# Kernel optimization log

Hardware: AMD Instinct MI355X
Metric: run time of the kernel (lower is better)

## Reference

```python
"""Hybrid streaming-encoder residual block (1 layer), parallel head groups.

x (BATCH, SEQ, D_MODEL) float32 -> y (BATCH, SEQ, D_MODEL).

Layer:  h = RMSNorm_pre(x)
        [conv-gates B, C, value v, gate z_c | ssm input u, gate z_s] = h @ W_in  (one combined projection)
        conv group : y_c = silu(z_c) * ( B * causal_dwconv3( C * v ) )            (LFM2 / Hymba short conv)
        ssm group  : y_s = silu(z_s) * halfGLU( gelu( Re(C s_t) + D u_t ) )        (S5, ZOH, associative scan)
        y = x + RMSNorm_post( concat(y_c, y_s) @ W_out )                           (sandwich norm)
All mixers are causal in time (stricter than chunk-causal).
"""
import math
import jax, jax.numpy as jnp
from jax import lax

D_MODEL = 2048
BATCH = 2
SEQ = 4096
DEPTH = 1

D_CONV = 1024
CONV_WIDTH = 3
D_SSM = 1024
SSM_GROUP = 16
SSM_GROUPS = D_SSM // SSM_GROUP
SSM_STATE = 64
D_MIX = D_CONV + D_SSM
N_IN = 4 * D_CONV + 2 * D_SSM
DT_MIN = 1e-3
DT_MAX = 1e-1
EPS = 1e-6


def rms_norm(x, g):
    xf = x.astype(jnp.float32)
    y = xf * lax.rsqrt(jnp.mean(xf * xf, axis=-1, keepdims=True) + EPS)
    return (y * g.astype(jnp.float32)).astype(x.dtype)


def causal_dwconv(h, w, b):
    L = h.shape[1]
    hp = jnp.pad(h, ((0, 0), (CONV_WIDTH - 1, 0), (0, 0)))
    out = b[None, None, :]
    for k in range(CONV_WIDTH):
        out = out + w[k][None, None, :] * hp[:, k:k + L, :]
    return out


def _scan_combine(e1, e2):
    a1r, a1i, b1r, b1i = e1
    a2r, a2i, b2r, b2i = e2
    ar = a2r * a1r - a2i * a1i
    ai = a2r * a1i + a2i * a1r
    br = a2r * b1r - a2i * b1i + b2r
    bi = a2r * b1i + a2i * b1r + b2i
    return (ar, ai, br, bi)


def s5_branch(u, a_re, a_im, log_dt, b_re, b_im, c_re, c_im, d_skip, w_glu, b_glu):
    f32 = jnp.float32
    uf = u.astype(f32)
    Bsz, L, _ = uf.shape
    ug = uf.reshape(Bsz, L, SSM_GROUPS, SSM_GROUP)
    lr, li = a_re.astype(f32), a_im.astype(f32)
    dt = jnp.exp(log_dt.astype(f32))[:, None]
    mag = jnp.exp(lr * dt)
    lbr, lbi = mag * jnp.cos(li * dt), mag * jnp.sin(li * dt)
    nr, ni = lbr - 1.0, lbi
    den = lr * lr + li * li
    qr = (nr * lr + ni * li) / den
    qi = (ni * lr - nr * li) / den
    br_, bi_ = b_re.astype(f32), b_im.astype(f32)
    bbr = qr[..., None] * br_ - qi[..., None] * bi_
    bbi = qr[..., None] * bi_ + qi[..., None] * br_
    bu_r = jnp.einsum('blgh,gph->blgp', ug, bbr)
    bu_i = jnp.einsum('blgh,gph->blgp', ug, bbi)
    ar = jnp.broadcast_to(lbr[None, None], bu_r.shape)
    ai = jnp.broadcast_to(lbi[None, None], bu_i.shape)
    _, _, s_r, s_i = lax.associative_scan(_scan_combine, (ar, ai, bu_r, bu_i), axis=1)
    y = (jnp.einsum('ghp,blgp->blgh', c_re.astype(f32), s_r)
         - jnp.einsum('ghp,blgp->blgh', c_im.astype(f32), s_i))
    y = y.reshape(Bsz, L, D_SSM) + d_skip.astype(f32)[None, None, :] * uf
    y = jax.nn.gelu(y)
    y = y * jax.nn.sigmoid(y @ w_glu.astype(f32) + b_glu.astype(f32))
    return y.astype(u.dtype)


def setup_inputs(seed: int = 0) -> dict:
    key = jax.random.key(seed)
    ks = jax.random.split(key, 20)
    f32 = jnp.float32
    x = jax.random.normal(ks[0], (BATCH, SEQ, D_MODEL), f32)
    norm_pre_g = 1.0 + 0.05 * jax.random.normal(ks[1], (D_MODEL,), f32)
    w_in = jax.random.normal(ks[2], (D_MODEL, N_IN), f32) * D_MODEL ** -0.5
    conv_w = jax.random.normal(ks[3], (CONV_WIDTH, D_CONV), f32) * CONV_WIDTH ** -0.5
    conv_b = 0.02 * jax.random.normal(ks[4], (D_CONV,), f32)
    n = jnp.arange(SSM_STATE, dtype=f32)[None, :]
    ssm_a_re = -0.5 + 0.01 * jax.random.normal(ks[5], (SSM_GROUPS, SSM_STATE), f32)
    ssm_a_im = math.pi * n + 0.01 * jax.random.normal(ks[6], (SSM_GROUPS, SSM_STATE), f32)
    ssm_log_dt = jax.random.uniform(ks[7], (SSM_GROUPS,), f32, math.log(DT_MIN), math.log(DT_MAX))
    bs = (2.0 * SSM_GROUP) ** -0.5
    ssm_b_re = jax.random.normal(ks[8], (SSM_GROUPS, SSM_STATE, SSM_GROUP), f32) * bs
    ssm_b_im = jax.random.normal(ks[9], (SSM_GROUPS, SSM_STATE, SSM_GROUP), f32) * bs
    cs = (2.0 * SSM_STATE) ** -0.5
    ssm_c_re = jax.random.normal(ks[10], (SSM_GROUPS, SSM_GROUP, SSM_STATE), f32) * cs
    ssm_c_im = jax.random.normal(ks[11], (SSM_GROUPS, SSM_GROUP, SSM_STATE), f32) * cs
    ssm_d = jax.random.normal(ks[12], (D_SSM,), f32)
    w_glu = jax.random.normal(ks[13], (D_SSM, D_SSM), f32) * D_SSM ** -0.5
    b_glu = 0.02 * jax.random.normal(ks[14], (D_SSM,), f32)
    w_out = jax.random.normal(ks[15], (D_MIX, D_MODEL), f32) * D_MIX ** -0.5
    norm_post_g = 1.0 + 0.05 * jax.random.normal(ks[16], (D_MODEL,), f32)
    return {"x": x, "norm_pre_g": norm_pre_g, "w_in": w_in, "conv_w": conv_w, "conv_b": conv_b,
            "ssm_a_re": ssm_a_re, "ssm_a_im": ssm_a_im, "ssm_log_dt": ssm_log_dt,
            "ssm_b_re": ssm_b_re, "ssm_b_im": ssm_b_im, "ssm_c_re": ssm_c_re, "ssm_c_im": ssm_c_im,
            "ssm_d": ssm_d, "w_glu": w_glu, "b_glu": b_glu, "w_out": w_out, "norm_post_g": norm_post_g}


def reference(x, norm_pre_g, w_in, conv_w, conv_b, ssm_a_re, ssm_a_im, ssm_log_dt,
              ssm_b_re, ssm_b_im, ssm_c_re, ssm_c_im, ssm_d, w_glu, b_glu, w_out, norm_post_g):
    for _ in range(DEPTH):
        h = rms_norm(x, norm_pre_g)
        proj = h @ w_in
        b_gate, c_gate, v, z_conv = jnp.split(proj[..., :4 * D_CONV], 4, axis=-1)
        u, z_ssm = jnp.split(proj[..., 4 * D_CONV:], 2, axis=-1)
        y_conv = b_gate * causal_dwconv(c_gate * v, conv_w, conv_b)
        y_conv = y_conv * jax.nn.silu(z_conv)
        y_ssm = s5_branch(u, ssm_a_re, ssm_a_im, ssm_log_dt, ssm_b_re, ssm_b_im,
                          ssm_c_re, ssm_c_im, ssm_d, w_glu, b_glu)
        y_ssm = y_ssm * jax.nn.silu(z_ssm)
        mix = jnp.concatenate([y_conv, y_ssm], axis=-1)
        x = x + rms_norm(mix @ w_out, norm_post_g)
    return x
```

## Files before the change

kernel.hip:

```cpp
#include <hip/hip_runtime.h>
#include <hip/hip_cooperative_groups.h>
#include <cstdio>
#include <cstdint>
namespace cg = cooperative_groups;
namespace pg8 {
#define PG8_LAS __attribute__((address_space(3)))
typedef unsigned short bf16_t;
typedef short bf16x8 __attribute__((ext_vector_type(8)));
typedef float f32x4 __attribute__((ext_vector_type(4)));
typedef unsigned u32x4 __attribute__((ext_vector_type(4)));
constexpr int BM = 256, BK = 64, HALF = 128, HTB = HALF * BK * 2  , STAGE_BYTES = 8 * HTB, NXCD = 8, WGM = 8;

__host__ __device__ __forceinline__ int lds_byte(int r, int c) { const int st = (r >> 4) * 2 + (c >> 5), rr = r & 15, cc = c & 31, ob = rr * 64 + cc * 2; return st * 1024 + (ob ^ (((ob >> 9) & 1) << 5)); }
__host__ __device__ __forceinline__ void stage_rc(int b, int& R, int& C) { const int st = b / 1024, sb = b % 1024, swz = sb ^ (((sb >> 9) & 1) << 5); R = (st >> 1) * 16 + swz / 64; C = (st & 1) * 32 + (swz % 64) / 2; }
__host__ __device__ __forceinline__ int perm32(int rho) { const int n = rho >> 4, i = rho & 15; return 8 * (i >> 2) + 4 * n + (i & 3); }

struct Unit { int pm, pn; };
struct Gemm { const bf16_t* A; const bf16_t* Bt; int M, N, K; };

struct StaticOrder {
    int nM, nN, nwg, G, c;
    __host__ __device__ void init(int M, int N, int G_, int c_) { nM = M / BM; nN = N / BM; nwg = nM * nN; G = G_; c = c_; }
    __host__ __device__ bool next(int i, Unit& u) const {
        const long L = (long)i * G + c; if (L >= nwg) return false;
        int wgid = (int)L; { const int q = nwg / NXCD, r = nwg % NXCD, xcd = wgid % NXCD, off = wgid / NXCD; wgid = (xcd < r ? xcd * (q + 1) : r * (q + 1) + (xcd - r) * q) + off; }
        const int nig = WGM * nN, gid = wgid / nig, fm = gid * WGM, gsz = (nM - fm) < WGM ? (nM - fm) : WGM;
        u.pm = fm + ((wgid % nig) % gsz); u.pn = (wgid % nig) / gsz; return true;
    }
    __device__ __forceinline__ void a_ready(const Unit&) const {}
    __device__ __forceinline__ void done(const Unit&) const {}
};

__device__ __forceinline__ unsigned cvt_pk_bf16(float lo, float hi) { unsigned r; asm volatile("v_cvt_pk_bf16_f32 %0, %1, %2" : "=v"(r) : "v"(lo), "v"(hi)); return r; }
__device__ __forceinline__ float bf_lo(unsigned w) { return __uint_as_float(w << 16); }
__device__ __forceinline__ float bf_hi(unsigned w) { return __uint_as_float(w & 0xffff0000u); }
__device__ __forceinline__ float sigmoidf_(float v) { return 1.0f / (1.0f + __expf(-v)); }

struct EpiProj {
    static constexpr bool PERM = true, AFTER_DRAIN = false;
    bf16_t* O; int ldc;
    __device__ __forceinline__ void operator()(const f32x4 (&acc)[2][2][4][2], const Unit& u, int wr, int wc, int fr, int fq) const {
        const int row0 = u.pm * BM + wr * 64 + fr; const int col0 = u.pn * BM + wc * 32 + 8 * fq;
#pragma unroll
        for (int ai = 0; ai < 2; ++ai)
#pragma unroll
            for (int m = 0; m < 4; ++m) { bf16_t* rowp = O + (size_t)(row0 + ai * HALF + m * 16) * ldc + col0;
#pragma unroll
                for (int bj = 0; bj < 2; ++bj) { const f32x4 v0 = acc[ai][bj][m][0], v1 = acc[ai][bj][m][1];
                    u32x4 w; w.x = cvt_pk_bf16(v0[0], v0[1]); w.y = cvt_pk_bf16(v0[2], v0[3]); w.z = cvt_pk_bf16(v1[0], v1[1]); w.w = cvt_pk_bf16(v1[2], v1[3]);
                    *(u32x4*)(rowp + bj * HALF) = w; } }
    }
};
struct EpiGlu {
    static constexpr bool PERM = true, AFTER_DRAIN = false;
    const bf16_t* YG; const bf16_t* Z; int ldz; const float* bias; bf16_t* O; int ldo;
    __device__ __forceinline__ void operator()(const f32x4 (&acc)[2][2][4][2], const Unit& u, int wr, int wc, int fr, int fq) const {
        const int row0 = u.pm * BM + wr * 64 + fr; const int col0 = u.pn * BM + wc * 32 + 8 * fq;
        f32x4 bv[2][2];
#pragma unroll
        for (int bj = 0; bj < 2; ++bj)
#pragma unroll
            for (int n = 0; n < 2; ++n) bv[bj][n] = *(const f32x4*)(bias + col0 + bj * HALF + 4 * n);
#pragma unroll
        for (int ai = 0; ai < 2; ++ai)
#pragma unroll
            for (int m = 0; m < 4; ++m) { const size_t row = (size_t)(row0 + ai * HALF + m * 16);
#pragma unroll
                for (int bj = 0; bj < 2; ++bj) { const int c = col0 + bj * HALF;
                    const u32x4 yw = *(const u32x4*)(YG + row * 1024 + c); const u32x4 zw = *(const u32x4*)(Z + row * ldz + c);
                    const f32x4 g0 = acc[ai][bj][m][0] + bv[bj][0], g1 = acc[ai][bj][m][1] + bv[bj][1];
                    float o[8]; const float gg[8] = {g0[0], g0[1], g0[2], g0[3], g1[0], g1[1], g1[2], g1[3]};
                    const unsigned yy[4] = {yw.x, yw.y, yw.z, yw.w}, zz[4] = {zw.x, zw.y, zw.z, zw.w};
#pragma unroll
                    for (int e = 0; e < 4; ++e) { const float y0 = bf_lo(yy[e]), y1 = bf_hi(yy[e]), z0 = bf_lo(zz[e]), z1 = bf_hi(zz[e]);
                        o[2 * e] = y0 * sigmoidf_(gg[2 * e]) * (z0 * sigmoidf_(z0)); o[2 * e + 1] = y1 * sigmoidf_(gg[2 * e + 1]) * (z1 * sigmoidf_(z1)); }
                    u32x4 w; w.x = cvt_pk_bf16(o[0], o[1]); w.y = cvt_pk_bf16(o[2], o[3]); w.z = cvt_pk_bf16(o[4], o[5]); w.w = cvt_pk_bf16(o[6], o[7]);
                    *(u32x4*)(O + row * ldo + c) = w; } }
    }
};
struct EpiOut {
    static constexpr bool PERM = false, AFTER_DRAIN = false;
    float* O; int ldc; float* SSQ;
    __device__ __forceinline__ void operator()(const f32x4 (&acc)[2][2][4][2], const Unit& u, int wr, int wc, int fr, int fq) const {
        const int row0 = u.pm * BM + wr * 64 + fr; const int col0 = u.pn * BM + wc * 32 + 4 * fq;
#pragma unroll
        for (int ai = 0; ai < 2; ++ai)
#pragma unroll
            for (int m = 0; m < 4; ++m) { const size_t row = (size_t)(row0 + ai * HALF + m * 16); float s = 0.f;
#pragma unroll
                for (int bj = 0; bj < 2; ++bj)
#pragma unroll
                    for (int n = 0; n < 2; ++n) { const f32x4 v = acc[ai][bj][m][n]; s += (v[0] * v[0] + v[1] * v[1]) + (v[2] * v[2] + v[3] * v[3]);
                        *(f32x4*)(O + row * ldc + col0 + bj * HALF + n * 16) = v; }
                s += __shfl_xor(s, 16); s += __shfl_xor(s, 32);
                if (fq == 0) SSQ[row * 32 + u.pn * 4 + wc] = s; }
    }
};

template <class Epi, class Sched, bool ALIGN_EPI = false, bool SP2 = false>
__device__ __forceinline__ void gemm_phase(PG8_LAS unsigned char* lds, const Gemm g, const Sched& S, const Epi& E) {
    const int tid = threadIdx.x, wid = __builtin_amdgcn_readfirstlane(tid >> 6), lane = tid & 63, wr = wid >> 2, wc = wid & 3, fr = lane & 15, fq = lane >> 4;
    const int K = g.K, nt = K / BK;
    unsigned voffA[2], voffB[2];
#pragma unroll
    for (int i = 0; i < 2; ++i) { int R, C; stage_rc(tid * 16 + i * 8192, R, C); const int Rb = Epi::PERM ? ((R & ~31) + perm32(R & 31)) : R;
        voffA[i] = (unsigned)(R * K + C) * 2u; voffB[i] = (unsigned)(Rb * K + C) * 2u; }
    const size_t kstep = (size_t)(BK * 2);
    const size_t hstep = (size_t)HALF * K * 2;
    const size_t tstep = 2 * hstep;
    const unsigned ldsw = (unsigned)wid * 1024u;
    const int aoff = lds_byte(wr * 64 + fr, fq * 8), boff = lds_byte(wc * 32 + fr, fq * 8);
#define PG8_SA(b, h) (((b) * 2 + (h)) * HTB)
#define PG8_SB(b, h) ((4 + (b) * 2 + (h)) * HTB)
#define PG8_STAGE(bufoff, gbase, voff) do { _Pragma("unroll") for (int _i = 0; _i < 2; ++_i) \
        __builtin_amdgcn_global_load_lds((const unsigned*)((const char*)(gbase) + (voff)[_i]), (PG8_LAS unsigned*)(lds + (bufoff) + ldsw + _i * 8192), 16, 0, 0); } while (0)
#define PG8_LDA(dst, b, h) do { _Pragma("unroll") for (int m = 0; m < 4; ++m) _Pragma("unroll") for (int k = 0; k < 2; ++k) dst[m][k] = *(const PG8_LAS bf16x8*)(lds + PG8_SA(b, h) + aoff + m * 2048 + k * 1024); } while (0)
#define PG8_LDB(dst, b, h) do { _Pragma("unroll") for (int n = 0; n < 2; ++n) _Pragma("unroll") for (int k = 0; k < 2; ++k) dst[n][k] = *(const PG8_LAS bf16x8*)(lds + PG8_SB(b, h) + boff + n * 2048 + k * 1024); } while (0)
#define PG8_MMA(ai, bj, At, Bt) do { __builtin_amdgcn_s_setprio(1); _Pragma("unroll") for (int m = 0; m < 4; ++m) _Pragma("unroll") for (int n = 0; n < 2; ++n) _Pragma("unroll") for (int k = 0; k < 2; ++k) \
        acc[ai][bj][m][n] = __builtin_amdgcn_mfma_f32_16x16x32_bf16(Bt[n][k], At[m][k], acc[ai][bj][m][n], 0, 0, 0); __builtin_amdgcn_s_setprio(0); } while (0)
#define PG8_WAIT_V(n) asm volatile("s_waitcnt vmcnt(" #n ")" ::: "memory")
#define PG8_WAIT_L(n) asm volatile("s_waitcnt lgkmcnt(" #n ")" ::: "memory")
#define PG8_BAR __builtin_amdgcn_s_barrier()
#define PG8_SCHED __builtin_amdgcn_sched_barrier(0)
    Unit cur, nxt; int ui = 0;
    if (!S.next(0, cur)) return;
    f32x4 acc[2][2][4][2];
#pragma unroll
    for (int a = 0; a < 2; ++a)
#pragma unroll
        for (int b = 0; b < 2; ++b)
#pragma unroll
            for (int m = 0; m < 4; ++m)
#pragma unroll
                for (int n = 0; n < 2; ++n) acc[a][b][m][n] = (f32x4){0.f, 0.f, 0.f, 0.f};
    bf16x8 At[4][2], B0[2][2], B1[2][2];
    const char* cA = (const char*)g.A + (size_t)cur.pm * tstep; const char* cB = (const char*)g.Bt + (size_t)cur.pn * tstep;
    S.a_ready(cur);
    if constexpr (SP2) {
        PG8_STAGE(PG8_SB(0, 0), cB, voffB); PG8_STAGE(PG8_SB(0, 1), cB + hstep, voffB); PG8_STAGE(PG8_SA(0, 0), cA, voffA); PG8_STAGE(PG8_SA(0, 1), cA + hstep, voffA);
        if (wr == 1) PG8_BAR;
        PG8_WAIT_V(2); PG8_BAR;
        PG8_STAGE(PG8_SB(1, 0), cB + kstep, voffB); PG8_STAGE(PG8_SA(1, 0), cA + kstep, voffA); PG8_STAGE(PG8_SB(1, 1), cB + hstep + kstep, voffB);
        PG8_WAIT_V(6); PG8_BAR;
    } else {
        PG8_STAGE(PG8_SB(0, 0), cB, voffB); PG8_STAGE(PG8_SA(0, 0), cA, voffA); PG8_STAGE(PG8_SB(0, 1), cB + hstep, voffB); PG8_STAGE(PG8_SA(0, 1), cA + hstep, voffA);
        if (wr == 1) PG8_BAR;
        PG8_WAIT_V(4); PG8_BAR;
        PG8_STAGE(PG8_SB(1, 0), cB + kstep, voffB); PG8_STAGE(PG8_SA(1, 0), cA + kstep, voffA); PG8_STAGE(PG8_SB(1, 1), cB + hstep + kstep, voffB);
        PG8_WAIT_V(6); PG8_BAR;
    }
    for (;;) {
        const bool has_next = S.next(ui + 1, nxt);
        const char* nA = has_next ? (const char*)g.A + (size_t)nxt.pm * tstep : cA; const char* nB = has_next ? (const char*)g.Bt + (size_t)nxt.pn * tstep : cB;
        for (int t = 0; t < nt; t += 2) {
            const bool last = (t == nt - 2);
            const char* a1 = cA + (size_t)(t + 1) * kstep;
            const char* a2 = last ? nA : cA + (size_t)(t + 2) * kstep; const char* b2 = last ? nB : cB + (size_t)(t + 2) * kstep;
            const char* a3 = a2 + kstep; const char* b3 = b2 + kstep;
            if (last && has_next) S.a_ready(nxt);
            if constexpr (SP2) {
            PG8_LDB(B0, 0, 0); PG8_LDB(B1, 0, 1); PG8_SCHED; PG8_LDA(At, 0, 0); PG8_STAGE(PG8_SA(1, 1), a1 + hstep, voffA);
            PG8_WAIT_V(8); PG8_WAIT_L(0); PG8_BAR; PG8_MMA(0, 0, At, B0); PG8_MMA(0, 1, At, B1); PG8_BAR; PG8_SCHED;
            PG8_LDA(At, 0, 1); PG8_STAGE(PG8_SB(0, 0), b2, voffB); PG8_STAGE(PG8_SB(0, 1), b2 + hstep, voffB); PG8_STAGE(PG8_SA(0, 0), a2, voffA);
            PG8_WAIT_V(8); PG8_WAIT_L(0); PG8_BAR; PG8_MMA(1, 0, At, B0); PG8_MMA(1, 1, At, B1); PG8_BAR; PG8_SCHED;
            PG8_LDB(B0, 1, 0); PG8_LDB(B1, 1, 1); PG8_SCHED; PG8_LDA(At, 1, 0); PG8_STAGE(PG8_SA(0, 1), a2 + hstep, voffA);
            PG8_WAIT_V(8); PG8_WAIT_L(0); PG8_BAR; PG8_MMA(0, 0, At, B0); PG8_MMA(0, 1, At, B1); PG8_BAR; PG8_SCHED;
            PG8_LDA(At, 1, 1); PG8_STAGE(PG8_SB(1, 0), b3, voffB); PG8_STAGE(PG8_SB(1, 1), b3 + hstep, voffB); PG8_STAGE(PG8_SA(1, 0), a3, voffA);
            PG8_WAIT_V(8); PG8_WAIT_L(0); PG8_BAR; PG8_MMA(1, 0, At, B0); PG8_MMA(1, 1, At, B1); PG8_BAR; PG8_SCHED;
            } else {
            PG8_LDB(B0, 0, 0); PG8_SCHED; PG8_LDA(At, 0, 0); PG8_STAGE(PG8_SA(1, 1), a1 + hstep, voffA);
            PG8_WAIT_L(8); PG8_BAR; PG8_WAIT_L(0); PG8_MMA(0, 0, At, B0); PG8_BAR; PG8_SCHED;
            PG8_LDB(B1, 0, 1); PG8_STAGE(PG8_SB(0, 0), b2, voffB);
            PG8_BAR; PG8_WAIT_L(0); PG8_MMA(0, 1, At, B1); PG8_BAR;
            PG8_LDA(At, 0, 1); PG8_STAGE(PG8_SA(0, 0), a2, voffA);
            PG8_BAR; PG8_WAIT_L(0); PG8_MMA(1, 0, At, B0); PG8_BAR; PG8_SCHED;
            PG8_STAGE(PG8_SB(0, 1), b2 + hstep, voffB);
            PG8_WAIT_V(6); PG8_BAR; PG8_MMA(1, 1, At, B1); PG8_BAR;
            PG8_LDB(B0, 1, 0); PG8_SCHED; PG8_LDA(At, 1, 0); PG8_STAGE(PG8_SA(0, 1), a2 + hstep, voffA);
            PG8_WAIT_L(8); PG8_BAR; PG8_WAIT_L(0); PG8_MMA(0, 0, At, B0); PG8_BAR; PG8_SCHED;
            PG8_LDB(B1, 1, 1); PG8_STAGE(PG8_SB(1, 0), b3, voffB);
            PG8_BAR; PG8_WAIT_L(0); PG8_MMA(0, 1, At, B1); PG8_BAR;
            PG8_LDA(At, 1, 1); PG8_STAGE(PG8_SA(1, 0), a3, voffA);
            PG8_BAR; PG8_WAIT_L(0); PG8_MMA(1, 0, At, B0); PG8_BAR; PG8_SCHED;
            PG8_STAGE(PG8_SB(1, 1), b3 + hstep, voffB);
            PG8_WAIT_V(6); PG8_BAR; PG8_MMA(1, 1, At, B1); PG8_BAR;
            }
        }
        if constexpr (ALIGN_EPI) { if (wr == 0) PG8_BAR; }
        if constexpr (!Epi::AFTER_DRAIN) { E(acc, cur, wr, wc, fr, fq); S.done(cur); }
        if (!has_next) break;
#pragma unroll
        for (int a = 0; a < 2; ++a)
#pragma unroll
            for (int b = 0; b < 2; ++b)
#pragma unroll
                for (int m = 0; m < 4; ++m)
#pragma unroll
                    for (int n = 0; n < 2; ++n) acc[a][b][m][n] = (f32x4){0.f, 0.f, 0.f, 0.f};
        cur = nxt; cA = nA; cB = nB; ++ui;
        if constexpr (ALIGN_EPI) { if (wr == 1) PG8_BAR; }
    }
    PG8_WAIT_V(0);
    if constexpr (!ALIGN_EPI) { if (wr == 0) PG8_BAR; }
    PG8_BAR;
    if constexpr (Epi::AFTER_DRAIN) { E.fused(acc, cur, wr, wc, fr, fq, lds, wid, lane); S.done(cur); }
#undef PG8_SA
#undef PG8_SB
#undef PG8_STAGE
#undef PG8_LDA
#undef PG8_LDB
#undef PG8_MMA
#undef PG8_WAIT_V
#undef PG8_WAIT_L
#undef PG8_BAR
#undef PG8_SCHED
}
}
constexpr int NWAVES = 8, NTHREADS = NWAVES * 64;
constexpr int BATCH = 2, SEQ = 4096, DM = 2048, M = BATCH * SEQ, NIN = 6144, DC = 1024, DS = 1024, DMIX = 2048;
constexpr int NG = 64, NP = 64, NH = 16;
constexpr int CH = 64, NCHUNK = M / CH;
constexpr int SUP = 8, NSUP = NCHUNK / SUP;
constexpr float EPS = 1e-6f;
constexpr size_t MiB = 1u << 20;
constexpr size_t WS_WIN = 1 * MiB, WS_WGLU = 25 * MiB, WS_WOUT = 27 * MiB, WS_XN = 35 * MiB, WS_PROJ = 67 * MiB, WS_YG = 163 * MiB, WS_MIX = 179 * MiB;
constexpr size_t WS_SSQ = 211 * MiB, WS_CS = 212 * MiB  , WS_ES = 216 * MiB  , WS_APOW = 217 * MiB  ;
constexpr size_t WS_BBAR = 218 * MiB  , WS_CMAT = 219 * MiB  , WS_END = 220 * MiB;
constexpr int RING_BYTES = 131072, LDS_BYTES = RING_BYTES + 1024;

#define GAS __attribute__((address_space(1)))
#define LAS __attribute__((address_space(3)))
typedef unsigned short bf16;
typedef unsigned v4u __attribute__((ext_vector_type(4)));
typedef unsigned v2u __attribute__((ext_vector_type(2)));
typedef float f32x4 __attribute__((ext_vector_type(4)));
typedef float f32x2 __attribute__((ext_vector_type(2)));
typedef float f32x16 __attribute__((ext_vector_type(16)));
typedef short bf16x8 __attribute__((ext_vector_type(8)));
#define LDS_WAIT() asm volatile("s_waitcnt lgkmcnt(0)" ::: "memory")
__device__ __forceinline__ unsigned f2bf(float f) { unsigned u = __builtin_bit_cast(unsigned, f); return (u + 0x7fffu + ((u >> 16) & 1u)) >> 16; }
__device__ __forceinline__ unsigned pk2(float lo, float hi) { return f2bf(lo) | (f2bf(hi) << 16); }
__device__ __forceinline__ float bf2f(bf16 h) { return __uint_as_float((unsigned)h << 16); }
using pg8::cvt_pk_bf16; using pg8::bf_lo; using pg8::bf_hi; using pg8::sigmoidf_;

struct Args { const float* in[17]; float* out; unsigned char* ws; int ph_lo, ph_hi; };

__device__ __forceinline__ float wave_sum(float v) {
#pragma unroll
    for (int o = 1; o < 64; o <<= 1) v += __shfl_xor(v, o);
    return v;
}
__device__ __forceinline__ void p0_transpose_item(const float* W, int K, int N, bf16* WT, LAS float* scr, int item, int lane) {
    const int nblk = N / 32, kb = item / nblk, nb = item % nblk, k0 = 64 * kb, n0 = 32 * nb;
#pragma unroll 8
    for (int i = 0; i < 32; ++i) { const int kk = 2 * i + (lane >> 5); scr[kk * 33 + (lane & 31)] = W[(size_t)(k0 + kk) * N + n0 + (lane & 31)]; }
    LDS_WAIT(); asm volatile("" ::: "memory");
    const int c = lane & 7;
#pragma unroll
    for (int j = 0; j < 4; ++j) { const int n = (lane >> 3) + 8 * j; const LAS float* s = scr + (8 * c) * 33 + n;
        v4u o; o.x = pk2(s[0 * 33], s[1 * 33]); o.y = pk2(s[2 * 33], s[3 * 33]); o.z = pk2(s[4 * 33], s[5 * 33]); o.w = pk2(s[6 * 33], s[7 * 33]);
        *(GAS v4u*)(WT + (size_t)(n0 + n) * K + k0 + 8 * c) = o; }
    LDS_WAIT(); asm volatile("" ::: "memory");
}
__device__ __forceinline__ void rms_row_to_bf16(const float* xrow, const float* g, bf16* orow, int lane) {
    const GAS f32x4* xr = (const GAS f32x4*)xrow + lane; const GAS f32x4* gr = (const GAS f32x4*)g + lane;
    f32x4 v[8]; float s = 0.f;
#pragma unroll
    for (int j = 0; j < 8; ++j) { v[j] = xr[64 * j]; s += (v[j].x * v[j].x + v[j].y * v[j].y) + (v[j].z * v[j].z + v[j].w * v[j].w); }
    const float rs = 1.0f / sqrtf(wave_sum(s) * (1.f / DM) + EPS);
    GAS v2u* o8 = (GAS v2u*)orow + lane;
#pragma unroll
    for (int j = 0; j < 8; ++j) { const f32x4 gg = gr[64 * j]; v2u o; o.x = cvt_pk_bf16(v[j].x * rs * gg.x, v[j].y * rs * gg.y); o.y = cvt_pk_bf16(v[j].z * rs * gg.z, v[j].w * rs * gg.w); o8[64 * j] = o; }
}
__device__ __forceinline__ void sincos_f64(float ang, float& s, float& c) {
    const double x = (double)ang, TWO_PI = 6.283185307179586476925; const double k = rint(x / TWO_PI); const double r = x - k * TWO_PI, r2 = r * r;
    double a = 1.0, b = 1.0;
#pragma unroll
    for (int n = 14; n >= 1; --n) { a = 1.0 - a * r2 / (double)((2 * n) * (2 * n + 1)); b = 1.0 - b * r2 / (double)((2 * n - 1) * (2 * n)); }
    s = (float)(r * a); c = (float)b;
}
__device__ __forceinline__ void cmul(float& xr, float& xi, float yr, float yi) { const float r = xr * yr - xi * yi, i = xr * yi + xi * yr; xr = r; xi = i; }
__device__ __forceinline__ void p0_ssm_params(const Args& a, int gp) {
    const int g = gp >> 6, p = gp & 63;
    const float lr = a.in[5][gp], li = a.in[6][gp], dt = expf(a.in[7][g]);
    const float mag = expf(lr * dt); float sn, cs; sincos_f64(li * dt, sn, cs);
    const float lbr = mag * cs, lbi = mag * sn;
    const float nr = lbr - 1.0f, ni = lbi, den = lr * lr + li * li;
    const float qr = (nr * lr + ni * li) / den, qi = (ni * lr - nr * li) / den;
    float* ap = (float*)(a.ws + WS_APOW) + (size_t)gp * 12;
    float pr = lbr, pi = lbi; ap[0] = pr; ap[1] = pi;
    cmul(pr, pi, lbr, lbi); ap[2] = pr; ap[3] = pi;
    cmul(pr, pi, lbr, lbi); ap[4] = pr; ap[5] = pi;
    cmul(pr, pi, lbr, lbi); ap[6] = pr; ap[7] = pi;
#pragma unroll
    for (int i = 0; i < 4; ++i) cmul(pr, pi, pr, pi);
    ap[8] = pr; ap[9] = pi;
#pragma unroll
    for (int i = 0; i < 3; ++i) cmul(pr, pi, pr, pi);
    ap[10] = pr; ap[11] = pi;
    bf16* BB = (bf16*)(a.ws + WS_BBAR); bf16* CM = (bf16*)(a.ws + WS_CMAT);
    const float* bre = a.in[8] + (size_t)gp * NH; const float* bim = a.in[9] + (size_t)gp * NH;
    const int nb0 = 2 * (p >> 5), col = p & 31;
    for (int h = 0; h < NH; ++h) {
        const float br = bre[h], bi = bim[h];
        const float bbr = qr * br - qi * bi, bbi = qr * bi + qi * br;
        const int lane = (h >> 3) * 32 + col, j = h & 7;
        BB[((size_t)(g * 4 + nb0) * 64 + lane) * 8 + j] = (bf16)f2bf(bbr);
        BB[((size_t)(g * 4 + nb0 + 1) * 64 + lane) * 8 + j] = (bf16)f2bf(bbi);
        const float cr = a.in[10][((size_t)g * NH + h) * NP + p], ci = a.in[11][((size_t)g * NH + h) * NP + p];
        const int kre = 4 * (p & 31) + 2 * (p >> 5), kim = kre + 1;
        { const int kk = kre >> 5, l2 = ((kre & 31) >> 3) * 16 + h, j2 = kre & 7; CM[((size_t)(g * 4 + kk) * 64 + l2) * 8 + j2] = (bf16)f2bf(cr); }
        { const int kk = kim >> 5, l2 = ((kim & 31) >> 3) * 16 + h, j2 = kim & 7; CM[((size_t)(g * 4 + kk) * 64 + l2) * 8 + j2] = (bf16)f2bf(-ci); }
    }
}

__device__ __forceinline__ void ssm_chunk(f32x16 (&acc)[2][4], const bf16x8 (&ua)[2], const bf16x8 (&bb)[4], const float (&ar)[2][4], const float (&ai)[2][4], float (&cr)[2], float (&ci)[2], int hf) {
    const f32x16 zero = {0.f, 0.f, 0.f, 0.f, 0.f, 0.f, 0.f, 0.f, 0.f, 0.f, 0.f, 0.f, 0.f, 0.f, 0.f, 0.f};
#pragma unroll
    for (int tb = 0; tb < 2; ++tb)
#pragma unroll
        for (int nb = 0; nb < 4; ++nb) acc[tb][nb] = __builtin_amdgcn_mfma_f32_32x32x16_bf16(ua[tb], bb[nb], zero, 0, 0, 0);
#pragma unroll
    for (int st = 0; st < 2; ++st) {
        const float a1r = ar[st][0], a1i = ai[st][0];
        float er[8], ei[8];
#pragma unroll
        for (int tb = 0; tb < 2; ++tb)
#pragma unroll
            for (int q = 0; q < 4; ++q) {
                float pr = acc[tb][2 * st][4 * q], pi = acc[tb][2 * st + 1][4 * q];
#pragma unroll
                for (int i = 1; i < 4; ++i) {
                    const float nr = acc[tb][2 * st][4 * q + i] + (a1r * pr - a1i * pi), ni = acc[tb][2 * st + 1][4 * q + i] + (a1r * pi + a1i * pr);
                    acc[tb][2 * st][4 * q + i] = nr; acc[tb][2 * st + 1][4 * q + i] = ni; pr = nr; pi = ni;
                }
                er[tb * 4 + q] = pr; ei[tb * 4 + q] = pi;
            }
        float c_r = cr[st], c_i = ci[st]; const float a4r = ar[st][3], a4i = ai[st][3];
        float mr[8], mi[8];
#pragma unroll
        for (int n8 = 0; n8 < 8; ++n8) {
            const float eor = __shfl_xor(er[n8], 32), eoi = __shfl_xor(ei[n8], 32);
            const float e0r = hf ? eor : er[n8], e0i = hf ? eoi : ei[n8], e1r = hf ? er[n8] : eor, e1i = hf ? ei[n8] : eoi;
            const float cer = c_r, cei = c_i;
            float tr = a4r * c_r - a4i * c_i + e0r, ti = a4r * c_i + a4i * c_r + e0i;
            const float cor = tr, coi = ti;
            c_r = a4r * tr - a4i * ti + e1r; c_i = a4r * ti + a4i * tr + e1i;
            mr[n8] = hf ? cor : cer; mi[n8] = hf ? coi : cei;
        }
        cr[st] = c_r; ci[st] = c_i;
#pragma unroll
        for (int tb = 0; tb < 2; ++tb)
#pragma unroll
            for (int q = 0; q < 4; ++q)
#pragma unroll
                for (int i = 0; i < 4; ++i) {
                    const float wr_ = ar[st][i], wi_ = ai[st][i], xr = mr[tb * 4 + q], xi = mi[tb * 4 + q];
                    acc[tb][2 * st][4 * q + i] += wr_ * xr - wi_ * xi; acc[tb][2 * st + 1][4 * q + i] += wr_ * xi + wi_ * xr;
                }
    }
}
__device__ __forceinline__ void ssm_load_consts(const Args& a, int g, int lane, bf16x8 (&bb)[4], float (&ar)[2][4], float (&ai)[2][4], float (&a64r)[2], float (&a64i)[2], float (&a512r)[2], float (&a512i)[2]) {
    const bf16x8* BB = (const bf16x8*)(a.ws + WS_BBAR);
#pragma unroll
    for (int nb = 0; nb < 4; ++nb) bb[nb] = BB[(size_t)(g * 4 + nb) * 64 + lane];
#pragma unroll
    for (int st = 0; st < 2; ++st) {
        const f32x4* ap = (const f32x4*)((const float*)(a.ws + WS_APOW) + (size_t)(g * 64 + st * 32 + (lane & 31)) * 12);
        const f32x4 v0 = ap[0], v1 = ap[1], v2 = ap[2];
        ar[st][0] = v0.x; ai[st][0] = v0.y; ar[st][1] = v0.z; ai[st][1] = v0.w; ar[st][2] = v1.x; ai[st][2] = v1.y; ar[st][3] = v1.z; ai[st][3] = v1.w;
        a64r[st] = v2.x; a64i[st] = v2.y; a512r[st] = v2.z; a512i[st] = v2.w;
    }
}
__device__ __forceinline__ void ssm_load_u(const bf16* PROJ, int chunk, int g, int lane, bf16x8 (&ua)[2]) {
#pragma unroll
    for (int tb = 0; tb < 2; ++tb) ua[tb] = *(const bf16x8*)(PROJ + (size_t)(chunk * CH + tb * 32 + (lane & 31)) * NIN + 4 * DC + g * NH + 8 * (lane >> 5));
}
__device__ __forceinline__ void ssm_pass1(const Args& a, int item, int lane) {
    const int sup = item >> 6, g = item & 63, hf = lane >> 5;
    const bf16* PROJ = (const bf16*)(a.ws + WS_PROJ);
    bf16x8 bb[4]; float ar[2][4], ai[2][4], a64r[2], a64i[2], a512r[2], a512i[2];
    ssm_load_consts(a, g, lane, bb, ar, ai, a64r, a64i, a512r, a512i);
    float cr[2] = {0.f, 0.f}, ci[2] = {0.f, 0.f};
    f32x2* CS = (f32x2*)(a.ws + WS_CS); f32x2* ES = (f32x2*)(a.ws + WS_ES);
    for (int k = 0; k < SUP; ++k) {
        const int chunk = sup * SUP + k;
        CS[(size_t)(chunk * NG + g) * NP + hf * 32 + (lane & 31)] = hf ? (f32x2){cr[1], ci[1]} : (f32x2){cr[0], ci[0]};
        bf16x8 ua[2]; ssm_load_u(PROJ, chunk, g, lane, ua);
        f32x16 acc[2][4];
        ssm_chunk(acc, ua, bb, ar, ai, cr, ci, hf);
    }
    ES[(size_t)(sup * NG + g) * NP + hf * 32 + (lane & 31)] = hf ? (f32x2){cr[1], ci[1]} : (f32x2){cr[0], ci[0]};
}
__device__ __forceinline__ float gelu_tanh(float v) {
    const float z = 0.7978845608028654f * (v + 0.044715f * v * v * v);
    const float t = 1.0f - 2.0f / (1.0f + __expf(2.0f * z));
    return 0.5f * v * (1.0f + t);
}
__device__ __forceinline__ void ssm_pass2(const Args& a, int item, int lane, LAS unsigned char* wl) {
    const int chunk = item >> 6, g = item & 63, hf = lane >> 5, j32 = lane & 31;
    const bf16* PROJ = (const bf16*)(a.ws + WS_PROJ);
    bf16x8 bb[4]; float ar[2][4], ai[2][4], a64r[2], a64i[2], a512r[2], a512i[2];
    ssm_load_consts(a, g, lane, bb, ar, ai, a64r, a64i, a512r, a512i);
    const f32x2* CS = (const f32x2*)(a.ws + WS_CS); const f32x2* ES = (const f32x2*)(a.ws + WS_ES);
    const int sup = chunk / SUP, kin = chunk % SUP, b = sup / (NSUP / BATCH), sb = sup % (NSUP / BATCH);
    float cr[2], ci[2];
#pragma unroll
    for (int st = 0; st < 2; ++st) {
        f32x2 es[7];
#pragma unroll
        for (int s = 0; s < 7; ++s) es[s] = (s < sb) ? ES[(size_t)((b * (NSUP / BATCH) + s) * NG + g) * NP + st * 32 + j32] : (f32x2){0.f, 0.f};
        float xr = 0.f, xi = 0.f;
#pragma unroll
        for (int s = 0; s < 7; ++s) if (s < sb) { const float tr = a512r[st] * xr - a512i[st] * xi + es[s].x, ti = a512r[st] * xi + a512i[st] * xr + es[s].y; xr = tr; xi = ti; }
        float pr = 1.f, pi = 0.f;
        for (int i = 0; i < kin; ++i) cmul(pr, pi, a64r[st], a64i[st]);
        const f32x2 c0 = CS[(size_t)(chunk * NG + g) * NP + st * 32 + j32];
        cr[st] = c0.x + pr * xr - pi * xi; ci[st] = c0.y + pr * xi + pi * xr;
    }
    bf16x8 ua[2]; ssm_load_u(PROJ, chunk, g, lane, ua);
    f32x16 acc[2][4];
    ssm_chunk(acc, ua, bb, ar, ai, cr, ci, hf);
    const bf16x8* CMp = (const bf16x8*)(a.ws + WS_CMAT);
    bf16x8 cm[4];
#pragma unroll
    for (int kk = 0; kk < 4; ++kk) cm[kk] = CMp[(size_t)(g * 4 + kk) * 64 + lane];
    const int chn = g * NH + (lane & 15); const float dsk = a.in[12][chn];
    bf16* YG = (bf16*)(a.ws + WS_YG);
    constexpr int ROWB = 272;
#pragma unroll
    for (int tb = 0; tb < 2; ++tb) {
#pragma unroll
        for (int r = 0; r < 16; ++r) { const int t = (r & 3) + 8 * (r >> 2) + 4 * hf;
            v2u w; w.x = cvt_pk_bf16(acc[tb][0][r], acc[tb][1][r]); w.y = cvt_pk_bf16(acc[tb][2][r], acc[tb][3][r]);
            *(LAS v2u*)(wl + t * ROWB + 8 * j32) = w; }
        LDS_WAIT();
#pragma unroll
        for (int t16 = 0; t16 < 2; ++t16) {
            f32x4 y = {0.f, 0.f, 0.f, 0.f};
#pragma unroll
            for (int kk = 0; kk < 4; ++kk) { const bf16x8 af = *(const LAS bf16x8*)(wl + (16 * t16 + (lane & 15)) * ROWB + (32 * kk + 8 * (lane >> 4)) * 2);
                y = __builtin_amdgcn_mfma_f32_16x16x32_bf16(af, cm[kk], y, 0, 0, 0); }
#pragma unroll
            for (int r = 0; r < 4; ++r) { const size_t token = (size_t)chunk * CH + 32 * tb + 16 * t16 + 4 * (lane >> 4) + r;
                const float u = bf2f(PROJ[token * NIN + 4 * DC + chn]);
                YG[token * DS + chn] = (bf16)f2bf(gelu_tanh(y[r] + dsk * u)); }
        }
        LDS_WAIT();
    }
}
__device__ __forceinline__ void conv_item(const Args& a, int item) {
    const int cg8 = item & 127, run = item >> 7, ch0 = cg8 * 8, t0 = run * 8;
    const bf16* PROJ = (const bf16*)(a.ws + WS_PROJ); bf16* MIX = (bf16*)(a.ws + WS_MIX);
    float w0[8], w1[8], w2[8], bs[8];
#pragma unroll
    for (int e = 0; e < 8; e += 4) { const f32x4 x0 = *(const f32x4*)(a.in[3] + ch0 + e), x1 = *(const f32x4*)(a.in[3] + DC + ch0 + e), x2 = *(const f32x4*)(a.in[3] + 2 * DC + ch0 + e), x3 = *(const f32x4*)(a.in[4] + ch0 + e);
#pragma unroll
        for (int q = 0; q < 4; ++q) { w0[e + q] = x0[q]; w1[e + q] = x1[q]; w2[e + q] = x2[q]; bs[e + q] = x3[q]; } }
    float p2[8], p1[8];
    if ((t0 % SEQ) == 0) {
#pragma unroll
        for (int e = 0; e < 8; ++e) { p2[e] = 0.f; p1[e] = 0.f; }
    } else {
        const v4u c2 = *(const v4u*)(PROJ + (size_t)(t0 - 2) * NIN + DC + ch0), v2 = *(const v4u*)(PROJ + (size_t)(t0 - 2) * NIN + 2 * DC + ch0);
        const v4u c1 = *(const v4u*)(PROJ + (size_t)(t0 - 1) * NIN + DC + ch0), v1 = *(const v4u*)(PROJ + (size_t)(t0 - 1) * NIN + 2 * DC + ch0);
#pragma unroll
        for (int e = 0; e < 4; ++e) { p2[2 * e] = bf_lo(c2[e]) * bf_lo(v2[e]); p2[2 * e + 1] = bf_hi(c2[e]) * bf_hi(v2[e]); p1[2 * e] = bf_lo(c1[e]) * bf_lo(v1[e]); p1[2 * e + 1] = bf_hi(c1[e]) * bf_hi(v1[e]); }
    }
#pragma unroll 2
    for (int i = 0; i < 8; ++i) {
        const bf16* row = PROJ + (size_t)(t0 + i) * NIN + ch0;
        const v4u bw = *(const v4u*)(row), cw = *(const v4u*)(row + DC), vw = *(const v4u*)(row + 2 * DC), zw = *(const v4u*)(row + 3 * DC);
        float o[8];
#pragma unroll
        for (int e = 0; e < 4; ++e) {
            const float cv0 = bf_lo(cw[e]) * bf_lo(vw[e]), cv1 = bf_hi(cw[e]) * bf_hi(vw[e]);
            const float k0 = bs[2 * e] + w0[2 * e] * p2[2 * e] + w1[2 * e] * p1[2 * e] + w2[2 * e] * cv0;
            const float k1 = bs[2 * e + 1] + w0[2 * e + 1] * p2[2 * e + 1] + w1[2 * e + 1] * p1[2 * e + 1] + w2[2 * e + 1] * cv1;
            const float z0 = bf_lo(zw[e]), z1 = bf_hi(zw[e]);
            o[2 * e] = bf_lo(bw[e]) * k0 * (z0 * sigmoidf_(z0)); o[2 * e + 1] = bf_hi(bw[e]) * k1 * (z1 * sigmoidf_(z1));
            p2[2 * e] = p1[2 * e]; p2[2 * e + 1] = p1[2 * e + 1]; p1[2 * e] = cv0; p1[2 * e + 1] = cv1;
        }
        v4u w; w.x = cvt_pk_bf16(o[0], o[1]); w.y = cvt_pk_bf16(o[2], o[3]); w.z = cvt_pk_bf16(o[4], o[5]); w.w = cvt_pk_bf16(o[6], o[7]);
        *(v4u*)(MIX + (size_t)(t0 + i) * DMIX + ch0) = w;
    }
}
__device__ __forceinline__ void final_row(const Args& a, int row, int lane) {
    const float* SSQ = (const float*)(a.ws + WS_SSQ);
    const float part = lane < 32 ? SSQ[(size_t)row * 32 + lane] : 0.f;
    const float rs = 1.0f / sqrtf(wave_sum(part) * (1.f / DM) + EPS);
    f32x4* orow = (f32x4*)(a.out + (size_t)row * DM) + lane; const f32x4* xr = (const f32x4*)(a.in[0] + (size_t)row * DM) + lane; const f32x4* gr = (const f32x4*)a.in[16] + lane;
#pragma unroll
    for (int j = 0; j < 8; ++j) { const f32x4 o = orow[64 * j], x = xr[64 * j], g = gr[64 * j]; orow[64 * j] = x + o * rs * g; }
}

__global__ void __launch_bounds__(NTHREADS, 2) fwd_kernel(Args args) {
    extern __shared__ __attribute__((aligned(16))) unsigned char lds_raw[];
    LAS unsigned char* lds = (LAS unsigned char*)lds_raw;
    const int tid = threadIdx.x, lane = tid & 63, wave = __builtin_amdgcn_readfirstlane(tid >> 6);
    const int G = gridDim.x, gw = blockIdx.x * NWAVES + wave, NGW = G * NWAVES;
    const int lo = args.ph_lo, hi = args.ph_hi;
    unsigned char* ws = args.ws;
#define IN(k) (lo <= (k) && (k) < hi)
#define SEAM(k) do { if (IN(k) && IN((k) + 1)) { cg::this_grid().sync(); } } while (0)
    if (IN(0)) {
        LAS float* scr = (LAS float*)(lds + wave * 16384);
        constexpr int I_IN = (DM / 64) * (NIN / 32), I_GLU = (DS / 64) * (DS / 32), I_OUT = (DMIX / 64) * (DM / 32);
        for (int it = gw; it < I_IN + I_GLU + I_OUT; it += NGW) {
            int r = it;
            if (r < I_IN) { p0_transpose_item(args.in[2], DM, NIN, (bf16*)(ws + WS_WIN), scr, r, lane); continue; } r -= I_IN;
            if (r < I_GLU) { p0_transpose_item(args.in[13], DS, DS, (bf16*)(ws + WS_WGLU), scr, r, lane); continue; } r -= I_GLU;
            p0_transpose_item(args.in[15], DMIX, DM, (bf16*)(ws + WS_WOUT), scr, r, lane);
        }
        for (int m = gw; m < M; m += NGW) rms_row_to_bf16(args.in[0] + (size_t)m * DM, args.in[1], (bf16*)(ws + WS_XN) + (size_t)m * DM, lane);
        { const int gt = (G - 1 - (int)blockIdx.x) * NTHREADS + tid; if (gt < NG * NP) p0_ssm_params(args, gt); }
        __syncthreads();
    }
    SEAM(0);
    if (IN(1)) {
        pg8::Gemm g{(const bf16*)(ws + WS_XN), (const bf16*)(ws + WS_WIN), M, NIN, DM}; pg8::StaticOrder S; S.init(M, NIN, G, (int)blockIdx.x);
        pg8::EpiProj E{(bf16*)(ws + WS_PROJ), NIN};
        pg8::gemm_phase<pg8::EpiProj, pg8::StaticOrder, true, true>(lds, g, S, E);
    }
    SEAM(1);
    if (IN(2)) { for (int it = gw; it < NSUP * NG; it += NGW) ssm_pass1(args, it, lane); }
    SEAM(2);
    if (IN(3)) {
        for (int it = gw; it < NCHUNK * NG; it += NGW) ssm_pass2(args, it, lane, lds + wave * 16384);
        for (int it = blockIdx.x * NTHREADS + tid; it < (M / 8) * (DC / 8); it += G * NTHREADS) conv_item(args, it);
        __syncthreads();
    }
    SEAM(3);
    if (IN(4)) {
        pg8::Gemm g{(const bf16*)(ws + WS_YG), (const bf16*)(ws + WS_WGLU), M, DS, DS}; pg8::StaticOrder S; S.init(M, DS, G, (int)blockIdx.x);
        pg8::EpiGlu E{(const bf16*)(ws + WS_YG), (const bf16*)(ws + WS_PROJ) + 5 * DC, NIN, args.in[14], (bf16*)(ws + WS_MIX) + DC, DMIX};
        pg8::gemm_phase<pg8::EpiGlu, pg8::StaticOrder, false, true>(lds, g, S, E);
    }
    SEAM(4);
    if (IN(5)) {
        pg8::Gemm g{(const bf16*)(ws + WS_MIX), (const bf16*)(ws + WS_WOUT), M, DM, DMIX}; pg8::StaticOrder S; S.init(M, DM, G, (int)blockIdx.x);
        pg8::EpiOut E{args.out, DM, (float*)(ws + WS_SSQ)};
        pg8::gemm_phase<pg8::EpiOut, pg8::StaticOrder, false, true>(lds, g, S, E);
    }
    SEAM(5);
    if (IN(6)) { for (int m = gw; m < M; m += NGW) final_row(args, m, lane); }
#undef IN
#undef SEAM
}

#ifndef MK_N_LAUNCHES
#define MK_N_LAUNCHES 1
#endif
constexpr int N_PHASES = 7;
extern "C" void kernel_launch(void* const* d_in, const int* in_sizes, int n_in, void* d_out, int out_size, void* d_ws, size_t ws_size, hipStream_t stream) {
    static int grid = 0;
    if (grid == 0) {
        if (n_in != 17 || out_size != M * DM || ws_size < WS_END) { fprintf(stderr, "kernel_launch: unexpected shapes (n_in %d, out %d, ws %zu)\n", n_in, out_size, ws_size); grid = -1; return; }
        int dev = 0, cus = 0, per_cu = 0;
        if (hipGetDevice(&dev) != hipSuccess || hipDeviceGetAttribute(&cus, hipDeviceAttributeMultiprocessorCount, dev) != hipSuccess) { grid = -1; return; }
        if (hipFuncSetAttribute((const void*)fwd_kernel, hipFuncAttributeMaxDynamicSharedMemorySize, LDS_BYTES) != hipSuccess) { fprintf(stderr, "kernel_launch: hipFuncSetAttribute failed\n"); grid = -1; return; }
        if (hipOccupancyMaxActiveBlocksPerMultiprocessor(&per_cu, (const void*)fwd_kernel, NTHREADS, LDS_BYTES) != hipSuccess || per_cu < 1) { fprintf(stderr, "kernel_launch: occupancy query gave %d\n", per_cu); (void)hipGetLastError(); grid = -1; return; }
        grid = cus * per_cu;
    }
    if (grid < 0) return;
    Args a{};
    for (int i = 0; i < 17; ++i) a.in[i] = (const float*)d_in[i];
    a.out = (float*)d_out; a.ws = (unsigned char*)d_ws;
    if (MK_N_LAUNCHES == 1) {
        a.ph_lo = 0; a.ph_hi = N_PHASES;
        void* kargs[] = {&a};
        const hipError_t e = hipLaunchCooperativeKernel((const void*)fwd_kernel, dim3(grid), dim3(NTHREADS), kargs, LDS_BYTES, stream);
        if (e != hipSuccess) fprintf(stderr, "kernel_launch: cooperative launch failed: %s (grid %d)\n", hipGetErrorString(e), grid);
    } else {
        for (int p = 0; p < N_PHASES; ++p) { a.ph_lo = p; a.ph_hi = p + 1; hipLaunchKernelGGL(fwd_kernel, dim3(grid), dim3(NTHREADS), LDS_BYTES, stream, a); }
    }
}
```

Baseline: 622.2 us.

## Replace cooperative grid sync with hierarchical per-XCD atomic barrier

Swaps cg::this_grid().sync() at phase seams for a custom two-level barrier. Blocks first count arrivals per XCD, then one leader per XCD joins a top-level counter, with generation flags and relaxed agent-scope atomics. The aim is to cut grid-barrier latency by keeping most spinning local to each XCD. The cost is a memset of the control region before every launch, a spin timeout fallback, and correctness risk if the XCD counts are miscounted; it also adds probe-only REPS macros that are inactive by default.

Result: faster. 507.0 us (-18.5%).

```diff
diff --git a/kernel.hip b/kernel.hip
--- a/kernel.hip
+++ b/kernel.hip
@@ -223,6 +223,7 @@
 constexpr int SUP = 8, NSUP = NCHUNK / SUP;
 constexpr float EPS = 1e-6f;
 constexpr size_t MiB = 1u << 20;
+constexpr size_t WS_CTL = 0, CTL_ZERO_BYTES = 65536;
 constexpr size_t WS_WIN = 1 * MiB, WS_WGLU = 25 * MiB, WS_WOUT = 27 * MiB, WS_XN = 35 * MiB, WS_PROJ = 67 * MiB, WS_YG = 163 * MiB, WS_MIX = 179 * MiB;
 constexpr size_t WS_SSQ = 211 * MiB, WS_CS = 212 * MiB  , WS_ES = 216 * MiB  , WS_APOW = 217 * MiB  ;
 constexpr size_t WS_BBAR = 218 * MiB  , WS_CMAT = 219 * MiB  , WS_END = 220 * MiB;
@@ -242,6 +243,75 @@
 __device__ __forceinline__ unsigned pk2(float lo, float hi) { return f2bf(lo) | (f2bf(hi) << 16); }
 __device__ __forceinline__ float bf2f(bf16 h) { return __uint_as_float((unsigned)h << 16); }
 using pg8::cvt_pk_bf16; using pg8::bf_lo; using pg8::bf_hi; using pg8::sigmoidf_;
+
+#define RLX_AGENT __ATOMIC_RELAXED, __HIP_MEMORY_SCOPE_AGENT
+#define XB_TMO      128
+#define XB_XCNT(j)  (256  + 64 * (j))
+#define XB_XSUB(j)  (1280 + 64 * (j))
+#define XB_XGEN(j)  (2304 + 64 * (j))
+#define XB_TOP      3328
+#define XB_TOPGEN   3392
+#define XCD_BAR_WORDS 3456
+#define XB_SPIN_CAP (1u << 18)
+
+__device__ __forceinline__ unsigned xb_ld(unsigned* p)              { return __hip_atomic_load(p, __ATOMIC_RELAXED, __HIP_MEMORY_SCOPE_AGENT); }
+__device__ __forceinline__ unsigned xb_add(unsigned* p, unsigned v) { return __hip_atomic_fetch_add(p, v, __ATOMIC_RELAXED, __HIP_MEMORY_SCOPE_AGENT); }
+__device__ __forceinline__ unsigned xb_xcc_id() { return (unsigned)__builtin_amdgcn_s_getreg((3 << 11) | 20) & 0xFu; }
+#define XB_SPIN(cond, bar) do { unsigned _sp = 0; while (cond) { __builtin_amdgcn_s_sleep(1); \
+    if ((++_sp & 255u) == 0u) { if (xb_ld(&(bar)[XB_TMO])) break; if (_sp > XB_SPIN_CAP) { atomicAdd(&(bar)[XB_TMO], 1u); break; } } } } while (0)
+
+struct XcdBarrier {
+    unsigned* bar; unsigned x;
+    volatile LAS unsigned* st;
+};
+
+__device__ __forceinline__ XcdBarrier xcd_barrier_post(unsigned* bar, volatile LAS unsigned* st) {
+    XcdBarrier b; b.bar = bar; b.x = xb_xcc_id(); b.st = st;
+    if (threadIdx.x == 0) (void)xb_add(&bar[XB_XCNT(b.x)], 1u);
+    return b;
+}
+__device__ __forceinline__ void xcd_barrier_complete(unsigned* bar, unsigned x, unsigned& nloc, unsigned& nx) {
+    const unsigned G = gridDim.x * gridDim.y * gridDim.z;
+    unsigned sum, cnt, mine, sp = 0u;
+    for (;;) {
+        sum = 0u; cnt = 0u; mine = 0u;
+#pragma unroll
+        for (unsigned j = 0; j < 16; ++j) { const unsigned c = xb_ld(&bar[XB_XCNT(j)]); sum += c; cnt += (c > 0u) ? 1u : 0u; mine = (j == x) ? c : mine; }
+        if (sum == G) break;
+        __builtin_amdgcn_s_sleep(1);
+        if ((++sp & 255u) == 0u) { if (xb_ld(&bar[XB_TMO])) break; if (sp > XB_SPIN_CAP) { atomicAdd(&bar[XB_TMO], 1u); break; } }
+    }
+    nloc = mine > 0u ? mine : 1u; nx = cnt > 0u ? cnt : 1u;
+}
+
+__device__ __forceinline__ void xcd_barrier(const XcdBarrier& b) {
+    asm volatile("s_waitcnt vmcnt(0)" ::: "memory");
+    __syncthreads();
+    if (threadIdx.x == 0) {
+        unsigned* bar = b.bar;
+        __builtin_amdgcn_s_waitcnt(0);
+        unsigned nloc = b.st[0], nx = b.st[1];
+        if (nloc == 0u) { xcd_barrier_complete(bar, b.x, nloc, nx); b.st[0] = nloc; b.st[1] = nx; }
+        const unsigned old = xb_add(&bar[XB_XSUB(b.x)], 1u);
+        const unsigned gen = old / nloc;
+        if (old + 1u == (gen + 1u) * nloc) {
+            __builtin_amdgcn_fence(__ATOMIC_RELEASE, "agent");
+            asm volatile("s_waitcnt vmcnt(0)" ::: "memory");
+            const unsigned og = xb_add(&bar[XB_TOP], 1u);
+            const unsigned tg = og / nx;
+            if (og + 1u == (tg + 1u) * nx) xb_add(&bar[XB_TOPGEN], 1u);
+            else XB_SPIN(xb_ld(&bar[XB_TOPGEN]) == tg, bar);
+            __builtin_amdgcn_fence(__ATOMIC_ACQUIRE, "agent");
+            xb_add(&bar[XB_XGEN(b.x)], 1u);
+            asm volatile("s_waitcnt vmcnt(0)" ::: "memory");
+        } else {
+            XB_SPIN(xb_ld(&bar[XB_XGEN(b.x)]) == gen, bar);
+            __builtin_amdgcn_fence(__ATOMIC_ACQUIRE, "agent");
+            asm volatile("s_waitcnt vmcnt(0)" ::: "memory");
+        }
+    }
+    __syncthreads();
+}
 
 struct Args { const float* in[17]; float* out; unsigned char* ws; int ph_lo, ph_hi; };
 
@@ -501,9 +571,19 @@
     const int G = gridDim.x, gw = blockIdx.x * NWAVES + wave, NGW = G * NWAVES;
     const int lo = args.ph_lo, hi = args.ph_hi;
     unsigned char* ws = args.ws;
+    volatile LAS unsigned* MISC = (volatile LAS unsigned*)(lds + RING_BYTES);
+    if (tid < 64) MISC[tid] = 0u;
+    __syncthreads();
+    if (lo < 0) cg::this_grid().sync();
+    XcdBarrier bar; bar.bar = (unsigned*)(ws + WS_CTL); bar.x = 0; bar.st = nullptr;
+    if (hi - lo > 1) bar = xcd_barrier_post((unsigned*)(ws + WS_CTL), MISC + 8);
+#ifndef PROBE_PHASE
+#define PROBE_PHASE -1
+#endif
 #define IN(k) (lo <= (k) && (k) < hi)
-#define SEAM(k) do { if (IN(k) && IN((k) + 1)) { cg::this_grid().sync(); } } while (0)
-    if (IN(0)) {
+#define REPS(k) for (int rep_ = 0; rep_ < ((k) == PROBE_PHASE ? 2 : 1); ++rep_)
+#define SEAM(k) do { if (IN(k) && IN((k) + 1)) { xcd_barrier(bar); } } while (0)
+    if (IN(0)) REPS(0) {
         LAS float* scr = (LAS float*)(lds + wave * 16384);
         constexpr int I_IN = (DM / 64) * (NIN / 32), I_GLU = (DS / 64) * (DS / 32), I_OUT = (DMIX / 64) * (DM / 32);
         for (int it = gw; it < I_IN + I_GLU + I_OUT; it += NGW) {
@@ -517,27 +597,27 @@
         __syncthreads();
     }
     SEAM(0);
-    if (IN(1)) {
+    if (IN(1)) REPS(1) {
         pg8::Gemm g{(const bf16*)(ws + WS_XN), (const bf16*)(ws + WS_WIN), M, NIN, DM}; pg8::StaticOrder S; S.init(M, NIN, G, (int)blockIdx.x);
         pg8::EpiProj E{(bf16*)(ws + WS_PROJ), NIN};
         pg8::gemm_phase<pg8::EpiProj, pg8::StaticOrder, true, true>(lds, g, S, E);
     }
     SEAM(1);
-    if (IN(2)) { for (int it = gw; it < NSUP * NG; it += NGW) ssm_pass1(args, it, lane); }
+    if (IN(2)) REPS(2) { for (int it = gw; it < NSUP * NG; it += NGW) ssm_pass1(args, it, lane); }
     SEAM(2);
-    if (IN(3)) {
+    if (IN(3)) REPS(3) {
         for (int it = gw; it < NCHUNK * NG; it += NGW) ssm_pass2(args, it, lane, lds + wave * 16384);
         for (int it = blockIdx.x * NTHREADS + tid; it < (M / 8) * (DC / 8); it += G * NTHREADS) conv_item(args, it);
         __syncthreads();
     }
     SEAM(3);
-    if (IN(4)) {
+    if (IN(4)) REPS(4) {
         pg8::Gemm g{(const bf16*)(ws + WS_YG), (const bf16*)(ws + WS_WGLU), M, DS, DS}; pg8::StaticOrder S; S.init(M, DS, G, (int)blockIdx.x);
         pg8::EpiGlu E{(const bf16*)(ws + WS_YG), (const bf16*)(ws + WS_PROJ) + 5 * DC, NIN, args.in[14], (bf16*)(ws + WS_MIX) + DC, DMIX};
         pg8::gemm_phase<pg8::EpiGlu, pg8::StaticOrder, false, true>(lds, g, S, E);
     }
     SEAM(4);
-    if (IN(5)) {
+    if (IN(5)) REPS(5) {
         pg8::Gemm g{(const bf16*)(ws + WS_MIX), (const bf16*)(ws + WS_WOUT), M, DM, DMIX}; pg8::StaticOrder S; S.init(M, DM, G, (int)blockIdx.x);
         pg8::EpiOut E{args.out, DM, (float*)(ws + WS_SSQ)};
         pg8::gemm_phase<pg8::EpiOut, pg8::StaticOrder, false, true>(lds, g, S, E);
@@ -567,6 +647,7 @@
     for (int i = 0; i < 17; ++i) a.in[i] = (const float*)d_in[i];
     a.out = (float*)d_out; a.ws = (unsigned char*)d_ws;
     if (MK_N_LAUNCHES == 1) {
+        if (hipMemsetAsync((char*)d_ws + WS_CTL, 0, CTL_ZERO_BYTES, stream) != hipSuccess) { fprintf(stderr, "kernel_launch: memset failed\n"); return; }
         a.ph_lo = 0; a.ph_hi = N_PHASES;
         void* kargs[] = {&a};
         const hipError_t e = hipLaunchCooperativeKernel((const void*)fwd_kernel, dim3(grid), dim3(NTHREADS), kargs, LDS_BYTES, stream);
```
